# Kernel tuning notes

Measured on AMD Instinct MI355X. Metric: run time of the kernel, lower is better.

The kernel has to match this reference:

```python
"""Hybrid streaming encoder step, YOCO-style dual path.

Layers 0..N_A-1: RMSNorm -> multi-scale retention (RetNet, chunkwise-recurrent, per-token causal) -> residual,
                 RMSNorm -> SwiGLU -> residual.
After layer N_A-1 the residual stream is RMSNorm-ed once and projected to ONE shared K/V (grouped, 4 kv heads)
and per-head log-forget values log f = log_sigmoid(w_f.x + b_f).
Layers N_A..DEPTH-1: RMSNorm -> query proj -> forgetting attention (FoX) over the shared K/V with logit bias
                 F[t]-F[s] (F = cumsum log f), per-token causal, 128-query blocks -> residual; RMSNorm -> SwiGLU -> residual.
Final RMSNorm.

Inputs:
  x_prompt   (BATCH, SEQ, D_MODEL)        first SEQ frames of BATCH new streams (positions 0..SEQ-1)
  x_sample   (DEC_BATCH, DEC_SEQ, D_MODEL) next frames of running streams (positions PAST_LEN..)
  state_ret  (N_A, DEC_BATCH, RET_HEADS, RET_DK, RET_DV)   retention state per A layer
  cache_k    (DEC_BATCH, PAST_LEN, FOX_KV_HEADS, FOX_HD)   shared keys
  cache_v    (DEC_BATCH, PAST_LEN, FOX_KV_HEADS, FOX_HD)   shared values
  cache_logf (DEC_BATCH, PAST_LEN, FOX_HEADS)              shared per-row log-forget values
  then weights.
Output tuple:
  (y_prompt (BATCH,SEQ,D), y_sample (DEC_BATCH,DEC_SEQ,D),
   ret_state_prompt (N_A,BATCH,H,DK,DV), k_prompt (BATCH,SEQ,KVH,HD), v_prompt (BATCH,SEQ,KVH,HD),
   logf_prompt (BATCH,SEQ,FOX_HEADS),
   ret_state_sample (N_A,DEC_BATCH,H,DK,DV), k_sample (DEC_BATCH,DEC_SEQ,KVH,HD), v_sample (DEC_BATCH,DEC_SEQ,KVH,HD),
   logf_sample (DEC_BATCH,DEC_SEQ,FOX_HEADS))
"""
import jax, jax.numpy as jnp
from jax import lax

D_MODEL = 2048
BATCH = 4
SEQ = 8192
DEPTH = 2
DEC_BATCH = 8
DEC_SEQ = 32
PAST_LEN = 1024

CHUNK = 64
N_A = DEPTH // 2
N_B = DEPTH - N_A
RET_HEADS = 8
RET_DK = D_MODEL // RET_HEADS
RET_DV = 2 * D_MODEL // RET_HEADS
RET_QK = RET_HEADS * RET_DK
RET_V = RET_HEADS * RET_DV
ROPE_BASE = 10000.0
FOX_HEADS = 16
FOX_HD = D_MODEL // FOX_HEADS
FOX_KV_HEADS = 4
FOX_GROUP = FOX_HEADS // FOX_KV_HEADS
Q_BLOCK = 128
D_FF = -(-8 * D_MODEL // (3 * 256)) * 256
NORM_EPS = 1e-6
GN_EPS = 1e-5


F32 = jnp.float32


def _rmsnorm(x, g):
    x32 = x.astype(F32)
    y = x32 * lax.rsqrt(jnp.mean(x32 * x32, axis=-1, keepdims=True) + NORM_EPS)
    return (y * g.astype(F32)).astype(x.dtype)


def _swiglu(xn, wg, wu, wd):
    return (jax.nn.silu(xn @ wg) * (xn @ wu)) @ wd


def _rope(x, pos):
    half = x.shape[-1] // 2
    inv = ROPE_BASE ** (-jnp.arange(half, dtype=F32) / half)
    ang = pos.astype(F32)[:, None] * inv[None, :]
    cos = jnp.cos(ang)[None, :, None, :]
    sin = jnp.sin(ang)[None, :, None, :]
    x1, x2 = x[..., :half], x[..., half:]
    return jnp.concatenate([x1 * cos - x2 * sin, x1 * sin + x2 * cos], axis=-1)


def _log_gamma():
    return jnp.log(1.0 - jnp.exp2(-5.0 - jnp.arange(RET_HEADS, dtype=F32)))


def _ret_chunk(S, q, k, v, lg):
    c = q.shape[1]
    idx = jnp.arange(c, dtype=F32)
    diff = idx[:, None] - idx[None, :]
    dmask = jnp.where(diff >= 0, jnp.exp(lg[:, None, None] * jnp.maximum(diff, 0.0)), 0.0)
    scores = jnp.einsum('blhd,bmhd->bhlm', q, k) * dmask[None]
    inner = jnp.einsum('bhlm,bmhe->blhe', scores, v)
    cross = jnp.einsum('blhd,bhde->blhe', q, S) * jnp.exp(lg[None, :] * (idx[:, None] + 1.0))[None, :, :, None]
    kw = jnp.exp(lg[None, :] * (c - 1.0 - idx)[:, None])
    S_new = jnp.exp(lg * c)[None, :, None, None] * S + jnp.einsum('blhd,blhe->bhde', k * kw[None, :, :, None], v)
    return S_new, inner + cross


def _retention(xn, S0, pos, w_in, w_o):
    B, L, _ = xn.shape
    proj = xn @ w_in
    q, k, v, g = jnp.split(proj, [RET_QK, 2 * RET_QK, 2 * RET_QK + RET_V], axis=-1)
    q = _rope(q.reshape(B, L, RET_HEADS, RET_DK).astype(F32), pos)
    k = _rope(k.reshape(B, L, RET_HEADS, RET_DK).astype(F32), pos) * (RET_DK ** -0.5)
    v = v.reshape(B, L, RET_HEADS, RET_DV).astype(F32)
    c = min(CHUNK, L)
    n = L // c
    def to_chunks(t):
        return t.reshape(B, n, c, *t.shape[2:]).swapaxes(0, 1)
    lg = _log_gamma()
    S_fin, o = lax.scan(lambda S, xs: _ret_chunk(S, xs[0], xs[1], xs[2], lg), S0.astype(F32),
                        (to_chunks(q), to_chunks(k), to_chunks(v)))
    o = o.swapaxes(0, 1).reshape(B, L, RET_HEADS, RET_DV)
    mu = jnp.mean(o, axis=-1, keepdims=True)
    var = jnp.mean(jnp.square(o - mu), axis=-1, keepdims=True)
    o = (o - mu) * lax.rsqrt(var + GN_EPS)
    o = o.reshape(B, L, RET_V) * jax.nn.silu(g.astype(F32))
    return o.astype(xn.dtype) @ w_o, S_fin


def _shared_kv(h, norm_kv, w_k, w_v, w_f, b_f):
    B, L, _ = h.shape
    hn = _rmsnorm(h, norm_kv)
    k = (hn @ w_k).reshape(B, L, FOX_KV_HEADS, FOX_HD)
    v = (hn @ w_v).reshape(B, L, FOX_KV_HEADS, FOX_HD)
    logf = jax.nn.log_sigmoid((hn @ w_f).astype(F32) + b_f.astype(F32))
    return k, v, logf


def _fox_block(q, fq, qpos, k, v, fk, kpos):
    s = jnp.einsum('bqkgd,bskd->bkgqs', q, k).astype(F32) * (FOX_HD ** -0.5)
    s = s + jnp.transpose(fq, (0, 2, 3, 1))[..., None] - jnp.transpose(fk, (0, 2, 3, 1))[..., None, :]
    mask = kpos[None, :] <= qpos[:, None]
    p = jax.nn.softmax(jnp.where(mask, s, -jnp.inf), axis=-1)
    return jnp.einsum('bkgqs,bskd->bqkgd', p.astype(v.dtype), v)


def _fox(xn, k, v, F, q_start, w_q, w_o):
    B, Lq, _ = xn.shape
    Lk = k.shape[1]
    q = (xn @ w_q).reshape(B, Lq, FOX_KV_HEADS, FOX_GROUP, FOX_HD)
    Fk = F.reshape(B, Lk, FOX_KV_HEADS, FOX_GROUP)
    Fq = Fk[:, q_start:]
    kpos = jnp.arange(Lk)
    qpos = q_start + jnp.arange(Lq)
    qblk = min(Q_BLOCK, Lq)
    nb = Lq // qblk
    def blocks(t):
        return t.reshape(B, nb, qblk, *t.shape[2:]).swapaxes(0, 1)
    o = lax.map(lambda a: _fox_block(a[0], a[1], a[2], k, v, Fk, kpos),
                (blocks(q), blocks(Fq), qpos.reshape(nb, qblk)))
    o = o.swapaxes(0, 1).reshape(B, Lq, FOX_HEADS * FOX_HD)
    return o @ w_o


def setup_inputs(seed: int = 0) -> dict:
    key = jax.random.key(seed)
    ks = jax.random.split(key, 24)
    def w(k, shape, fan_in):
        return jax.random.normal(k, shape, F32) * (fan_in ** -0.5)
    def gain(k, shape):
        return 1.0 + 0.02 * jax.random.normal(k, shape, F32)
    return {
        'x_prompt': jax.random.normal(ks[0], (BATCH, SEQ, D_MODEL), F32),
        'x_sample': jax.random.normal(ks[1], (DEC_BATCH, DEC_SEQ, D_MODEL), F32),
        'state_ret': 0.5 * jax.random.normal(ks[2], (N_A, DEC_BATCH, RET_HEADS, RET_DK, RET_DV), F32),
        'cache_k': jax.random.normal(ks[3], (DEC_BATCH, PAST_LEN, FOX_KV_HEADS, FOX_HD), F32),
        'cache_v': jax.random.normal(ks[4], (DEC_BATCH, PAST_LEN, FOX_KV_HEADS, FOX_HD), F32),
        'cache_logf': jax.nn.log_sigmoid(4.0 + jax.random.normal(ks[5], (DEC_BATCH, PAST_LEN, FOX_HEADS), F32)),
        'norm_mix': gain(ks[6], (DEPTH, D_MODEL)),
        'norm_ffn': gain(ks[7], (DEPTH, D_MODEL)),
        'norm_kv': gain(ks[8], (D_MODEL,)),
        'norm_final': gain(ks[9], (D_MODEL,)),
        'w_ret_in': w(ks[10], (N_A, D_MODEL, 2 * RET_QK + 2 * RET_V), D_MODEL),
        'w_ret_o': w(ks[11], (N_A, RET_V, D_MODEL), RET_V),
        'w_kv_k': w(ks[12], (D_MODEL, FOX_KV_HEADS * FOX_HD), D_MODEL),
        'w_kv_v': w(ks[13], (D_MODEL, FOX_KV_HEADS * FOX_HD), D_MODEL),
        'w_kv_f': w(ks[14], (D_MODEL, FOX_HEADS), D_MODEL),
        'b_kv_f': jnp.linspace(1.0, 6.0, FOX_HEADS, dtype=F32) + 0.1 * jax.random.normal(ks[15], (FOX_HEADS,), F32),
        'w_fox_q': w(ks[16], (N_B, D_MODEL, FOX_HEADS * FOX_HD), D_MODEL),
        'w_fox_o': w(ks[17], (N_B, FOX_HEADS * FOX_HD, D_MODEL), FOX_HEADS * FOX_HD),
        'w_ffn_gate': w(ks[18], (DEPTH, D_MODEL, D_FF), D_MODEL),
        'w_ffn_up': w(ks[19], (DEPTH, D_MODEL, D_FF), D_MODEL),
        'w_ffn_down': w(ks[20], (DEPTH, D_FF, D_MODEL), D_FF),
    }


def reference(x_prompt, x_sample, state_ret, cache_k, cache_v, cache_logf, norm_mix, norm_ffn, norm_kv,
              norm_final, w_ret_in, w_ret_o, w_kv_k, w_kv_v, w_kv_f, b_kv_f, w_fox_q, w_fox_o,
              w_ffn_gate, w_ffn_up, w_ffn_down):
    Bp, Lp, _ = x_prompt.shape
    Ls = x_sample.shape[1]
    past = cache_k.shape[1]
    pos_p = jnp.arange(Lp)
    pos_s = past + jnp.arange(Ls)
    hp, hs = x_prompt, x_sample
    S_p_list, S_s_list = [], []
    for layer in range(DEPTH):
        if layer < N_A:
            S0p = jnp.zeros((Bp, RET_HEADS, RET_DK, RET_DV), F32)
            yp, Sp = _retention(_rmsnorm(hp, norm_mix[layer]), S0p, pos_p, w_ret_in[layer], w_ret_o[layer])
            ys, Ss = _retention(_rmsnorm(hs, norm_mix[layer]), state_ret[layer], pos_s, w_ret_in[layer], w_ret_o[layer])
            S_p_list.append(Sp)
            S_s_list.append(Ss)
        else:
            if layer == N_A:
                k_p, v_p, lf_p = _shared_kv(hp, norm_kv, w_kv_k, w_kv_v, w_kv_f, b_kv_f)
                k_s, v_s, lf_s = _shared_kv(hs, norm_kv, w_kv_k, w_kv_v, w_kv_f, b_kv_f)
                F_p = jnp.cumsum(lf_p, axis=1)
                k_all = jnp.concatenate([cache_k.astype(k_s.dtype), k_s], axis=1)
                v_all = jnp.concatenate([cache_v.astype(v_s.dtype), v_s], axis=1)
                F_s = jnp.cumsum(jnp.concatenate([cache_logf.astype(F32), lf_s], axis=1), axis=1)
            j = layer - N_A
            yp = _fox(_rmsnorm(hp, norm_mix[layer]), k_p, v_p, F_p, 0, w_fox_q[j], w_fox_o[j])
            ys = _fox(_rmsnorm(hs, norm_mix[layer]), k_all, v_all, F_s, past, w_fox_q[j], w_fox_o[j])
        hp = hp + yp
        hs = hs + ys
        hp = hp + _swiglu(_rmsnorm(hp, norm_ffn[layer]), w_ffn_gate[layer], w_ffn_up[layer], w_ffn_down[layer])
        hs = hs + _swiglu(_rmsnorm(hs, norm_ffn[layer]), w_ffn_gate[layer], w_ffn_up[layer], w_ffn_down[layer])
    y_prompt = _rmsnorm(hp, norm_final)
    y_sample = _rmsnorm(hs, norm_final)
    ret_state_prompt = jnp.stack(S_p_list, axis=0)
    ret_state_sample = jnp.stack(S_s_list, axis=0)
    return (y_prompt, y_sample, ret_state_prompt, k_p, v_p, lf_p, ret_state_sample, k_s, v_s, lf_s)
```

## Files before the change

### kernel.hip

```cpp
#include <hip/hip_runtime.h>
#include <hip/hip_cooperative_groups.h>
#include <cstdio>
#include <cstdint>
namespace cg = cooperative_groups;
__device__ __forceinline__ int opaque_tid() { int t = threadIdx.x; asm volatile("" : "+v"(t)); return t; }
namespace pg8 {
#define PG8_LAS __attribute__((address_space(3)))
typedef unsigned short bf16_t;
typedef short bf16x8 __attribute__((ext_vector_type(8)));
typedef float f32x4 __attribute__((ext_vector_type(4)));
typedef unsigned u32x4 __attribute__((ext_vector_type(4)));
constexpr int BM = 256, BK = 64, HALF = 128, HTB = HALF * BK * 2  , STAGE_BYTES = 8 * HTB, NXCD = 8, WGM = 4;

__host__ __device__ __forceinline__ int lds_byte(int r, int c) { const int st = (r >> 4) * 2 + (c >> 5), rr = r & 15, cc = c & 31, ob = rr * 64 + cc * 2; return st * 1024 + (ob ^ (((ob >> 9) & 1) << 5)); }
__host__ __device__ __forceinline__ void stage_rc(int b, int& R, int& C) { const int st = b / 1024, sb = b % 1024, swz = sb ^ (((sb >> 9) & 1) << 5); R = (st >> 1) * 16 + swz / 64; C = (st & 1) * 32 + (swz % 64) / 2; }
__host__ __device__ __forceinline__ int perm32(int rho) { const int n = rho >> 4, i = rho & 15; return 8 * (i >> 2) + 4 * n + (i & 3); }

struct Unit { int pm, pn; };
struct Gemm { const bf16_t* A; const bf16_t* Bt; int M, N, K, lda; };

struct StaticOrder {
    int nM, nN, nwg, G, c;
    __host__ __device__ void init(int M, int N, int G_, int c_) { nM = M / BM; nN = N / BM; nwg = nM * nN; G = G_; c = c_; }
    __host__ __device__ bool next(int i, Unit& u) const {
// ... 119 lines not shown
#undef PG8_STAGE
#undef PG8_LDA
#undef PG8_LDB
#undef PG8_MMA
#undef PG8_WAIT_V
#undef PG8_WAIT_L
#undef PG8_BAR
#undef PG8_SCHED
}
}
constexpr int DM = 2048, TP = 32768, TSMP = 256, TALL = 33024, SEQ = 8192, NPROJ = 12288, DFF = 5632, PASTL = 1024, LKS = 1056;
constexpr size_t PJ_Q = 0, PJ_K = (size_t)TALL * 2048, PJ_V = (size_t)TALL * 4096, PJ_G = (size_t)TALL * 8192;
__device__ __forceinline__ size_t hrow(int row, int h) { return row < TP ? ((size_t)((row >> 13) * 8 + h) << 13) + (row & 8191) : (size_t)262144 + (size_t)((((row - TP) >> 5) * 8 + h) << 5) + ((row - TP) & 31); }
#define GAS __attribute__((address_space(1)))
#define LAS __attribute__((address_space(3)))
typedef unsigned short bf16_t;
typedef float f32x4 __attribute__((ext_vector_type(4)));
typedef unsigned u32x4 __attribute__((ext_vector_type(4)));
typedef unsigned u32x2 __attribute__((ext_vector_type(2)));
typedef short bf16x8 __attribute__((ext_vector_type(8)));
typedef short s16x4 __attribute__((ext_vector_type(4)));

namespace pg8 {
__device__ __forceinline__ float silu_f(float g) { return g * __builtin_amdgcn_rcpf(1.0f + __builtin_amdgcn_exp2f(-1.4426950408889634f * g)); }
struct EpiBf16P {
    static constexpr bool PERM = true, AFTER_DRAIN = false;
    bf16_t* O; int ldc;
    __device__ __forceinline__ void operator()(const f32x4 (&acc)[2][2][4][2], const Unit& u, int wr, int wc, int fr, int fq) const {
        const int row0 = u.pm * BM + wr * 64 + fr, col0 = u.pn * BM + wc * 32 + 8 * fq;
#pragma unroll
        for (int ai = 0; ai < 2; ++ai)
#pragma unroll
            for (int m = 0; m < 4; ++m) { bf16_t* rowp = O + (size_t)(row0 + ai * HALF + m * 16) * ldc + col0;
#pragma unroll
                for (int bj = 0; bj < 2; ++bj) { const f32x4 v0 = acc[ai][bj][m][0], v1 = acc[ai][bj][m][1];
                    u32x4 w; w.x = cvt_pk_bf16(v0[0], v0[1]); w.y = cvt_pk_bf16(v0[2], v0[3]); w.z = cvt_pk_bf16(v1[0], v1[1]); w.w = cvt_pk_bf16(v1[2], v1[3]);
                    *(u32x4*)(rowp + bj * HALF) = w; } }
    }
};
struct EpiRetIn {
    static constexpr bool PERM = true, AFTER_DRAIN = false;
    bf16_t* O; const float* cosT; const float* sinT;
    __device__ __forceinline__ void operator()(const f32x4 (&acc)[2][2][4][2], const Unit& u, int wr, int wc, int fr, int fq) const {
        const int row0 = u.pm * BM + wr * 64 + fr, cl = wc * 32 + 8 * fq;
        if (u.pn < 16) {
            const bool isk = u.pn >= 8; const int h = u.pn & 7;
            const float lg2 = __log2f(1.0f - exp2f(-5.0f - (float)h));
#pragma unroll
            for (int ai = 0; ai < 2; ++ai) {
                f32x4 cs[4][4]; float scv[4];
#pragma unroll
                for (int m = 0; m < 4; ++m) {
                    const int row = row0 + ai * HALF + m * 16; int pos, l;
                    if (row < TP) { pos = row & (SEQ - 1); l = row & 63; } else { const int s = (row - TP) & 31; pos = PASTL + s; l = s; }
                    scv[m] = isk ? exp2f(-lg2 * (float)l) * 0.0625f : exp2f(lg2 * (float)l);
                    const float* cp = cosT + (size_t)pos * 128 + cl; const float* sp = sinT + (size_t)pos * 128 + cl;
                    cs[m][0] = *(const f32x4*)cp; cs[m][1] = *(const f32x4*)(cp + 4); cs[m][2] = *(const f32x4*)sp; cs[m][3] = *(const f32x4*)(sp + 4); }
#pragma unroll
                for (int m = 0; m < 4; ++m) {
                    const int row = row0 + ai * HALF + m * 16; const float sc = scv[m];
                    const f32x4 c0 = cs[m][0], c1 = cs[m][1], s0 = cs[m][2], s1 = cs[m][3];
                    const f32x4 x1a = acc[ai][0][m][0], x1b = acc[ai][0][m][1], x2a = acc[ai][1][m][0], x2b = acc[ai][1][m][1];
                    const f32x4 o1a = (x1a * c0 - x2a * s0) * sc, o1b = (x1b * c1 - x2b * s1) * sc, o2a = (x1a * s0 + x2a * c0) * sc, o2b = (x1b * s1 + x2b * c1) * sc;
                    bf16_t* rowp = O + (isk ? PJ_K : PJ_Q) + hrow(row, h) * 256 + cl;
                    u32x4 w; w.x = cvt_pk_bf16(o1a[0], o1a[1]); w.y = cvt_pk_bf16(o1a[2], o1a[3]); w.z = cvt_pk_bf16(o1b[0], o1b[1]); w.w = cvt_pk_bf16(o1b[2], o1b[3]);
                    *(u32x4*)rowp = w;
                    w.x = cvt_pk_bf16(o2a[0], o2a[1]); w.y = cvt_pk_bf16(o2a[2], o2a[3]); w.z = cvt_pk_bf16(o2b[0], o2b[1]); w.w = cvt_pk_bf16(o2b[2], o2b[3]);
                    *(u32x4*)(rowp + HALF) = w; }
                asm volatile("" ::: "memory"); }
        } else {
            const bool isv = u.pn < 32; const int hv = (u.pn - 16) >> 1, e0 = ((u.pn - 16) & 1) * 256 + cl;
#pragma unroll
            for (int ai = 0; ai < 2; ++ai)
#pragma unroll
                for (int m = 0; m < 4; ++m) { const int row = row0 + ai * HALF + m * 16;
                    bf16_t* rowp = isv ? O + PJ_V + hrow(row, hv) * 512 + e0 : O + PJ_G + (size_t)row * 4096 + (u.pn - 32) * BM + cl;
#pragma unroll
                    for (int bj = 0; bj < 2; ++bj) { const f32x4 v0 = acc[ai][bj][m][0], v1 = acc[ai][bj][m][1];
                        u32x4 w; w.x = cvt_pk_bf16(v0[0], v0[1]); w.y = cvt_pk_bf16(v0[2], v0[3]); w.z = cvt_pk_bf16(v1[0], v1[1]); w.w = cvt_pk_bf16(v1[2], v1[3]);
                        *(u32x4*)(rowp + bj * HALF) = w; } }
        }
    }
};
struct EpiRes {
    static constexpr bool PERM = false, AFTER_DRAIN = false;
    const float* baseP; const float* baseS; float* out; bf16_t* hb; float* ssq;
    __device__ __forceinline__ void operator()(const f32x4 (&acc)[2][2][4][2], const Unit& u, int wr, int wc, int fr, int fq) const {
        const int row0 = u.pm * BM + wr * 64 + fr, col0 = u.pn * BM + wc * 32 + 4 * fq;
#pragma unroll
        for (int ai = 0; ai < 2; ++ai) {
            f32x4 bv[4][2][2];
#pragma unroll
            for (int m = 0; m < 4; ++m) { const int row = row0 + ai * HALF + m * 16;
                const float* b = (row < TP ? baseP + (size_t)row * DM : baseS + (size_t)(row - TP) * DM) + col0;
#pragma unroll
                for (int bj = 0; bj < 2; ++bj)
#pragma unroll
                    for (int n = 0; n < 2; ++n) bv[m][bj][n] = *(const f32x4*)(b + bj * HALF + n * 16); }
#pragma unroll
            for (int m = 0; m < 4; ++m) { const int row = row0 + ai * HALF + m * 16; float* o = out + (size_t)row * DM + col0; float ss = 0.f;
#pragma unroll
                for (int bj = 0; bj < 2; ++bj)
#pragma unroll
                    for (int n = 0; n < 2; ++n) { const f32x4 v = bv[m][bj][n] + acc[ai][bj][m][n]; if (out) *(f32x4*)(o + bj * HALF + n * 16) = v;
                        if (hb) { u32x2 w; w.x = cvt_pk_bf16(v[0], v[1]); w.y = cvt_pk_bf16(v[2], v[3]); *(u32x2*)(hb + (size_t)row * DM + col0 + bj * HALF + n * 16) = w; }
                        ss += (v[0] * v[0] + v[1] * v[1]) + (v[2] * v[2] + v[3] * v[3]); }
                if (ssq) { ss += __shfl_xor(ss, 16); ss += __shfl_xor(ss, 32);
                    if (fq == 0) (void)__hip_atomic_fetch_add(ssq + row, ss, __ATOMIC_RELAXED, __HIP_MEMORY_SCOPE_AGENT); } }
            asm volatile("" ::: "memory"); }
    }
};
struct EpiSwiglu {
    static constexpr bool PERM = true, AFTER_DRAIN = false;
    bf16_t* O; const float* ssq;
    __device__ __forceinline__ void operator()(const f32x4 (&acc)[2][2][4][2], const Unit& u, int wr, int wc, int fr, int fq) const {
        const int row0 = u.pm * BM + wr * 64 + fr, col0 = u.pn * HALF + wc * 32 + 8 * fq;
        float rs[2][4];
#pragma unroll
        for (int ai = 0; ai < 2; ++ai)
#pragma unroll
            for (int m = 0; m < 4; ++m) rs[ai][m] = ssq[row0 + ai * HALF + m * 16];
#pragma unroll
        for (int ai = 0; ai < 2; ++ai)
#pragma unroll
            for (int m = 0; m < 4; ++m) { bf16_t* rowp = O + (size_t)(row0 + ai * HALF + m * 16) * DFF + col0; const float r = 1.0f / sqrtf(rs[ai][m] * (1.f / DM) + 1e-6f);
                const f32x4 g0 = acc[ai][0][m][0] * r, g1 = acc[ai][0][m][1] * r, u0 = acc[ai][1][m][0] * r, u1 = acc[ai][1][m][1] * r;
                f32x4 a0, a1;
#pragma unroll
                for (int j = 0; j < 4; ++j) { a0[j] = silu_f(g0[j]) * u0[j]; a1[j] = silu_f(g1[j]) * u1[j]; }
                u32x4 w; w.x = cvt_pk_bf16(a0[0], a0[1]); w.y = cvt_pk_bf16(a0[2], a0[3]); w.z = cvt_pk_bf16(a1[0], a1[1]); w.w = cvt_pk_bf16(a1[2], a1[3]);
                *(u32x4*)rowp = w; }
    }
};
struct EpiKVFQ {
    static constexpr bool PERM = false, AFTER_DRAIN = false;
    float* kP; float* vP; float* lfP; float* kS; float* vS; float* lfS; bf16_t* KB; bf16_t* VB; bf16_t* KALL; bf16_t* VALL; bf16_t* QB; const float* bf; const float* ssq;
    __device__ __forceinline__ void operator()(const f32x4 (&acc)[2][2][4][2], const Unit& u, int wr, int wc, int fr, int fq) const {
        const int row0 = u.pm * BM + wr * 64 + fr;
        float rs[2][4];
#pragma unroll
        for (int ai = 0; ai < 2; ++ai)
#pragma unroll
            for (int m = 0; m < 4; ++m) rs[ai][m] = 1.0f / sqrtf(ssq[row0 + ai * HALF + m * 16] * (1.f / DM) + 1e-6f);
        if (u.pn >= 5) {
            const int col0 = (u.pn - 5) * BM + wc * 32 + 4 * fq;
#pragma unroll
            for (int ai = 0; ai < 2; ++ai)
#pragma unroll
                for (int m = 0; m < 4; ++m) { bf16_t* bo = QB + (size_t)(row0 + ai * HALF + m * 16) * DM + col0;
#pragma unroll
                    for (int bj = 0; bj < 2; ++bj)
#pragma unroll
                        for (int n = 0; n < 2; ++n) { const f32x4 v = acc[ai][bj][m][n] * rs[ai][m]; u32x2 w; w.x = cvt_pk_bf16(v[0], v[1]); w.y = cvt_pk_bf16(v[2], v[3]); *(u32x2*)(bo + bj * HALF + n * 16) = w; } }
        } else if (u.pn < 4) {
            const bool isv = u.pn >= 2; const int col0 = (u.pn & 1) * BM + wc * 32 + 4 * fq;
            float* fP = isv ? vP : kP; float* fS = isv ? vS : kS; bf16_t* bP = isv ? VB : KB; bf16_t* bA = isv ? VALL : KALL;
#pragma unroll
            for (int ai = 0; ai < 2; ++ai)
#pragma unroll
                for (int m = 0; m < 4; ++m) { const int row = row0 + ai * HALF + m * 16; float* fo; bf16_t* bo;
                    if (row < TP) { fo = fP + (size_t)row * 512 + col0; bo = bP + (size_t)row * 512 + col0; }
                    else { const int r2 = row - TP; fo = fS + (size_t)r2 * 512 + col0; bo = bA + ((size_t)(r2 >> 5) * LKS + PASTL + (r2 & 31)) * 512 + col0; }
#pragma unroll
                    for (int bj = 0; bj < 2; ++bj)
#pragma unroll
                        for (int n = 0; n < 2; ++n) { const f32x4 v = acc[ai][bj][m][n] * rs[ai][m]; *(f32x4*)(fo + bj * HALF + n * 16) = v;
                            u32x2 w; w.x = cvt_pk_bf16(v[0], v[1]); w.y = cvt_pk_bf16(v[2], v[3]); *(u32x2*)(bo + bj * HALF + n * 16) = w; } }
        } else if (wc == 0) {
            const f32x4 bb = *(const f32x4*)(bf + 4 * fq);
#pragma unroll
            for (int ai = 0; ai < 2; ++ai)
#pragma unroll
                for (int m = 0; m < 4; ++m) { const int row = row0 + ai * HALF + m * 16; const f32x4 z = acc[ai][0][m][0] * rs[ai][m] + bb; f32x4 r;
#pragma unroll
                    for (int j = 0; j < 4; ++j) r[j] = fminf(z[j], 0.f) - log1pf(__expf(-fabsf(z[j])));
                    float* o = row < TP ? lfP + (size_t)row * 16 : lfS + (size_t)(row - TP) * 16; *(f32x4*)(o + 4 * fq) = r; }
        }
    }
};
}
namespace fox {
enum { ORDER_NATURAL = 0, ORDER_REVERSED = 1, ORDER_PAIRED = 2, ORDER_XCD = 4 };
constexpr int D = 128, QS = 2048, KS = 512, OS = 2048;
constexpr float THR = 8.f;
constexpr bool WSKIP = false;
constexpr float SCALE = 0.08838834764831845f;
constexpr int NW = 8, QBLK = 32, KVBLK = 64, QB = NW * QBLK;
constexpr int SHM_V = KVBLK * D * 2, SHM_K = KVBLK * D * 2;
constexpr int LDS_BYTES = 2 * SHM_V + 2 * SHM_K + NW * 64 * 4 + 2 * 64 * 4;
typedef unsigned short bf16;
typedef short bf16x8 __attribute__((ext_vector_type(8)));
// ... 548 lines not shown
    PH_IDS; unsigned char* ws = WSP;
    bf16_t* WIN = (bf16_t*)(ws + WS_WIN); bf16_t* WKVF = (bf16_t*)(ws + WS_WKVF);
    LAS float* scr = (LAS float*)(lds + wave * 16384);
    constexpr int I0 = 32 * 384;
    for (int it = gw; it < I0; it += NGW) tr_plain(INF(10), DM, NPROJ, WIN, 0, scr, it, lane);
    { const float* wf = INF(14); const float* nkv = INF(8);
      for (size_t i = gt; i < (size_t)256 * DM; i += NGT) { const int r = (int)(i >> 11), k = (int)(i & 2047); WKVF[(size_t)(1024 + r) * DM + k] = r < 16 ? (bf16_t)(pk2(wf[k * 16 + r] * nkv[k], 0.f) & 0xffffu) : (bf16_t)0; }
      float* ssq = (float*)(ws + WS_SSQ); for (size_t i = gt; i < (size_t)4 * TALL; i += NGT) ssq[i] = 0.f; }
    { float* COS = (float*)(ws + WS_COS); float* SIN = (float*)(ws + WS_SIN);
      for (size_t i = gt; i < (size_t)SEQ * 128; i += NGT) { const int pos = (int)(i >> 7), d = (int)(i & 127);
        const float inv = exp2f(-(float)d * (13.287712379549449f / 128.f));
        const double rev = (double)pos * (double)inv * 0.15915494309189535; const float fr = (float)(rev - __builtin_floor(rev));
        COS[i] = __builtin_amdgcn_cosf(fr); SIN[i] = __builtin_amdgcn_sinf(fr); } }
    { const float* x_p = INF(0); const float* x_s = INF(1); const float* nm = INF(6); bf16_t* XN0 = (bf16_t*)OUTP;
      for (int m = gw; m < TALL; m += NGW) rms_row<0>(m < TP ? x_p + (size_t)m * DM : x_s + (size_t)(m - TP) * DM, nm, XN0 + (size_t)m * DM, nullptr, nullptr, nullptr, lane); }
}
template <int JOB> __device__ __forceinline__ void ph_conv(LAS unsigned char* lds) {
    const int tid = opaque_tid(), lane = tid & 63, wave = __builtin_amdgcn_readfirstlane(tid >> 6);
    const int G = gridDim.x, first = G > 160 ? (JOB == 1 ? 48 : JOB == 3 ? 141 : 44) : 0;
    if ((int)blockIdx.x < first) return;
    const int gw = ((int)blockIdx.x - first) * NWAVES + wave, NGW = (G - first) * NWAVES;
    unsigned char* ws = WSP; LAS float* scr = (LAS float*)(lds + wave * 16384);
    constexpr int IG = 32 * 176, ID = 88 * 64, IQ = 32 * 64, IK = 32 * 16;
    if (JOB == 1) {
        bf16_t* WRO = (bf16_t*)(ws + WS_WRO); bf16_t* WGU0 = (bf16_t*)(ws + WS_WGU0);
        for (int it = gw; it < 64 * 64 + 2 * IG; it += NGW) { int r = it;
            if (r < 64 * 64) { tr_plain(INF(11), 4096, DM, WRO, 0, scr, r, lane); continue; } r -= 64 * 64;
            if (r < IG) { tr_gu(INF(18), WGU0, 0, scr, r, lane, INF(7)); continue; } r -= IG;
            tr_gu(INF(19), WGU0, 1, scr, r, lane, INF(7)); }
    } else if (JOB == 2) {
        bf16_t* WDN0 = (bf16_t*)(ws + WS_WDN0); bf16_t* WGU1 = (bf16_t*)(ws + WS_WGU1); bf16_t* WO = (bf16_t*)(ws + WS_WO); bf16_t* WKVF = (bf16_t*)(ws + WS_WKVF);
        for (int it = gw; it < ID + 2 * IQ + 2 * IK + IG; it += NGW) { int r = it;
            if (r < ID) { tr_plain(INF(20), DFF, DM, WDN0, 0, scr, r, lane); continue; } r -= ID;
            if (r < IQ) { tr_plain(INF(16), DM, DM, WKVF, 1280, scr, r, lane, INF(6) + DM); continue; } r -= IQ;
            if (r < IK) { tr_plain(INF(12), DM, 512, WKVF, 0, scr, r, lane, INF(8)); continue; } r -= IK;
            if (r < IK) { tr_plain(INF(13), DM, 512, WKVF, 512, scr, r, lane, INF(8)); continue; } r -= IK;
            if (r < IQ) { tr_plain(INF(17), DM, DM, WO, 0, scr, r, lane); continue; } r -= IQ;
            tr_gu(INF(18) + (size_t)DM * DFF, WGU1, 0, scr, r, lane, INF(7) + DM); }
    } else if (JOB == 3) {
        bf16_t* WGU1 = (bf16_t*)(ws + WS_WGU1);
        for (int it = gw; it < IG; it += NGW) tr_gu(INF(19) + (size_t)DM * DFF, WGU1, 1, scr, it, lane, INF(7) + DM);
    } else {
        bf16_t* WDN1 = (bf16_t*)(ws + WS_WDN1);
        for (int it = gw; it < ID; it += NGW) tr_plain(INF(20) + (size_t)DFF * DM, DFF, DM, WDN1, 0, scr, it, lane);
    }
}
__device__ __forceinline__ void ph_retin(LAS unsigned char* lds) {
    unsigned char* ws = WSP;
    pg8::Gemm g{(const bf16_t*)OUTP, (const bf16_t*)(ws + WS_WIN), TALL, NPROJ, DM, DM}; pg8::StaticOrder S; S.init(TALL, NPROJ, (int)gridDim.x, (int)blockIdx.x);
    pg8::EpiRetIn E{(bf16_t*)(ws + WS_BIG), (const float*)(ws + WS_COS), (const float*)(ws + WS_SIN)};
    pg8::gemm_phase<pg8::EpiRetIn, pg8::StaticOrder, true, true>(lds, g, S, E);
}
__device__ __forceinline__ void ph_retention(LAS unsigned char* lds) {
    const int G = gridDim.x;
    for (int it = blockIdx.x; it < 256; it += G) { const int bh = (it & 7) * 4 + (it >> 6), es = (it >> 3) & 7, b = bh >> 3, h = bh & 7;
        ret::ret_item((LAS char*)lds, (const bf16_t*)BIGP, (size_t)(b * 8 + h) * SEQ, (bf16_t*)OUTP, 128, 64, h, es, nullptr, OUTP + OUT_SP + (size_t)(b * 8 + h) * 256 * 512); }
    for (int it = blockIdx.x; it < 512; it += G) { const int bh = (it & 7) * 8 + (it >> 6), es = (it >> 3) & 7, b = bh >> 3, h = bh & 7;
        ret::ret_item((LAS char*)lds, (const bf16_t*)BIGP, (size_t)262144 + (size_t)(b * 8 + h) * 32, (bf16_t*)OUTP, 1, 32, h, es, INF(2) + (size_t)(b * 8 + h) * 256 * 512, OUTP + OUT_SS + (size_t)(b * 8 + h) * 256 * 512); }
}
__device__ __forceinline__ void ph_groupnorm() {
    PH_IDS; bf16_t* PROJ = (bf16_t*)BIGP; const bf16_t* OB = (const bf16_t*)OUTP;
    for (int it0 = gw * 4; it0 < TALL * 8; it0 += NGW * 4) {
        u32x4 ovv[4], gvv[4];
#pragma unroll
        for (int q = 0; q < 4; ++q) { const int it = it0 + q, row = it >> 3, h = it & 7;
            ovv[q] = *(const u32x4*)(OB + hrow(row, h) * 512 + lane * 8); gvv[q] = *(const u32x4*)(PROJ + PJ_G + (size_t)row * 4096 + h * 512 + lane * 8); }
#pragma unroll
        for (int q = 0; q < 4; ++q) { const int it = it0 + q, row = it >> 3, h = it & 7; const u32x4 ov = ovv[q], gv = gvv[q];
            bf16_t* op = PROJ + PJ_G + (size_t)row * 4096 + h * 512 + lane * 8;
            float o[8], g[8]; const unsigned ow[4] = {ov.x, ov.y, ov.z, ov.w}, gwd[4] = {gv.x, gv.y, gv.z, gv.w};
#pragma unroll
            for (int j = 0; j < 4; ++j) { o[2 * j] = __uint_as_float(ow[j] << 16); o[2 * j + 1] = __uint_as_float(ow[j] & 0xffff0000u); g[2 * j] = __uint_as_float(gwd[j] << 16); g[2 * j + 1] = __uint_as_float(gwd[j] & 0xffff0000u); }
            float s = 0.f;
#pragma unroll
            for (int j = 0; j < 8; ++j) s += o[j];
            const float mu = wave_sum(s) * (1.f / 512.f); float qq = 0.f;
#pragma unroll
            for (int j = 0; j < 8; ++j) { o[j] -= mu; qq += o[j] * o[j]; }
            const float rstd = 1.0f / sqrtf(wave_sum(qq) * (1.f / 512.f) + 1e-5f);
#pragma unroll
            for (int j = 0; j < 8; ++j) o[j] = o[j] * rstd * pg8::silu_f(g[j]);
            u32x4 w; w.x = pk2(o[0], o[1]); w.y = pk2(o[2], o[3]); w.z = pk2(o[4], o[5]); w.w = pk2(o[6], o[7]); *(u32x4*)op = w; } }
}
template <bool FIRST, int MROWS = TALL, bool NOF32 = false> __device__ __forceinline__ void ph_res_gemm(LAS unsigned char* lds, unsigned char* a_ptr, size_t w_off, int K, int lda, bf16_t* hb, int ssq_idx) {
    unsigned char* ws = WSP; float* Hres = OUTP + OUT_Y;
    pg8::Gemm g{(const bf16_t*)a_ptr, (const bf16_t*)(ws + w_off), MROWS, DM, K, lda}; pg8::StaticOrder S; S.init(MROWS, DM, (int)gridDim.x, (int)blockIdx.x);
    pg8::EpiRes E{FIRST ? INF(0) : Hres, FIRST ? INF(1) : Hres + (size_t)TP * DM, NOF32 ? (float*)nullptr : Hres, hb, ssq_idx >= 0 ? (float*)(ws + WS_SSQ) + (size_t)ssq_idx * TALL : nullptr};
    pg8::gemm_phase<pg8::EpiRes, pg8::StaticOrder, true, true>(lds, g, S, E);
}
template <bool FIRST = false, bool NOF32 = false> __device__ __forceinline__ void ph_sample_res(const unsigned char* a_ptr, int lda, size_t w_off, int K, bf16_t* hb, int ssq_idx) {
    const int tid = opaque_tid(), lane = tid & 63, wave = __builtin_amdgcn_readfirstlane(tid >> 6), fr = lane & 15, fq = lane >> 4;
    unsigned char* ws = WSP; float* Hs = OUTP + OUT_Y + (size_t)TP * DM;
    const bf16_t* A = (const bf16_t*)a_ptr; const bf16_t* Wt = (const bf16_t*)(ws + w_off);
    float* ssq = ssq_idx >= 0 ? (float*)(ws + WS_SSQ) + (size_t)ssq_idx * TALL + TP : nullptr;
    for (int it = blockIdx.x; it < 256; it += gridDim.x) {
        const int n0 = (it >> 1) * 16, row = (it & 1) * 128 + 16 * wave + fr;
        const bf16_t* bp = Wt + (size_t)(n0 + fr) * K + 8 * fq; const bf16_t* ap = A + (size_t)row * lda + 8 * fq;
        f32x4 acc = {0.f, 0.f, 0.f, 0.f};
        bf16x8 bA[8], aA[8], bB[8], aB[8];
#define SR_LOAD(B_, A_, kk) do { _Pragma("unroll") for (int s_ = 0; s_ < 8; ++s_) { B_[s_] = *(const bf16x8*)(bp + (kk) + 32 * s_); A_[s_] = *(const bf16x8*)(ap + (kk) + 32 * s_); } } while (0)
#define SR_MMA(B_, A_) do { _Pragma("unroll") for (int s_ = 0; s_ < 8; ++s_) acc = __builtin_amdgcn_mfma_f32_16x16x32_bf16(B_[s_], A_[s_], acc, 0, 0, 0); } while (0)
        SR_LOAD(bA, aA, 0);
        for (int k0 = 0; k0 < K; k0 += 512) {
            SR_LOAD(bB, aB, k0 + 256);
            SR_MMA(bA, aA);
            if (k0 + 512 < K) SR_LOAD(bA, aA, k0 + 512);
            SR_MMA(bB, aB);
        }
#undef SR_LOAD
#undef SR_MMA
        float* o = Hs + (size_t)row * DM + n0 + 4 * fq;
        const f32x4 v = (FIRST ? *(const f32x4*)(INF(1) + (size_t)row * DM + n0 + 4 * fq) : *(const f32x4*)o) + acc; if (!NOF32) *(f32x4*)o = v;
        if (hb) { u32x2 w; w.x = pk2(v[0], v[1]); w.y = pk2(v[2], v[3]); *(u32x2*)(hb + (size_t)(TP + row) * DM + n0 + 4 * fq) = w; }
        if (ssq) { float ss = (v[0] * v[0] + v[1] * v[1]) + (v[2] * v[2] + v[3] * v[3]); ss += __shfl_xor(ss, 16); ss += __shfl_xor(ss, 32);
            if (fq == 0) (void)__hip_atomic_fetch_add(ssq + row, ss, __ATOMIC_RELAXED, __HIP_MEMORY_SCOPE_AGENT); }
    }
}
template <int MODE> __device__ __forceinline__ void ph_rms(const float* g1, size_t o1_off, const float* g2, size_t o2_off) {
    PH_IDS; float* Hres = OUTP + OUT_Y; unsigned char* ws = WSP;
    for (int m = gw; m < TALL; m += NGW) rms_row<MODE>(Hres + (size_t)m * DM, g1, (bf16_t*)(ws + o1_off) + (size_t)m * DM, g2, (bf16_t*)(ws + o2_off) + (size_t)m * DM, Hres + (size_t)m * DM, lane);
}
__device__ __forceinline__ void ph_cache_cvt() {
    PH_IDS; const float* cache_k = INF(3); const float* cache_v = INF(4); bf16_t* KALL = (bf16_t*)(BIGP + BIG_KALL); bf16_t* VALL = (bf16_t*)(BIGP + BIG_VALL);
    for (size_t i = gt; i < (size_t)8 * PASTL * 512 / 4; i += NGT) { const size_t e = i * 4, b = e / ((size_t)PASTL * 512), r = e % ((size_t)PASTL * 512);
        const f32x4 kv = *(const f32x4*)(cache_k + e), vv = *(const f32x4*)(cache_v + e); u32x2 w; w.x = pk2(kv.x, kv.y); w.y = pk2(kv.z, kv.w); *(u32x2*)(KALL + b * LKS * 512 + r) = w;
        w.x = pk2(vv.x, vv.y); w.y = pk2(vv.z, vv.w); *(u32x2*)(VALL + b * LKS * 512 + r) = w; }
}
__device__ __forceinline__ void ph_kvfq(LAS unsigned char* lds) {
    unsigned char* ws = WSP; unsigned char* big = ws + WS_BIG; float* out = OUTP;
    pg8::Gemm g{(const bf16_t*)(big + BIG_XN), (const bf16_t*)(ws + WS_WKVF), TALL, 3328, DM, DM}; pg8::StaticOrder S; S.init(TALL, 3328, (int)gridDim.x, (int)blockIdx.x);
    pg8::EpiKVFQ E{out + OUT_KP, out + OUT_VP, out + OUT_LFP, out + OUT_KS, out + OUT_VS, out + OUT_LFS, (bf16_t*)(big + BIG_KB), (bf16_t*)(big + BIG_VB), (bf16_t*)(big + BIG_KALL), (bf16_t*)(big + BIG_VALL),
                    (bf16_t*)(big + BIG_ACT), INF(15), (const float*)(ws + WS_SSQ) + (size_t)1 * TALL};
    pg8::gemm_phase<pg8::EpiKVFQ, pg8::StaticOrder, true, true>(lds, g, S, E);
}
__device__ __forceinline__ void ph_cumsum(LAS unsigned char* lds) {
    PH_IDS; const float* cache_lf = INF(5); const float* out = OUTP; float* FB = (float*)(WSP + WS_FB); float* FS = (float*)(WSP + WS_FS);
    for (int it = blockIdx.x; it < 64 + 128; it += G) {
        LAS float* wtot = (LAS float*)lds;
        const bool smp = it >= 64; const int bh = smp ? it - 64 : it, b = bh >> 4, h = bh & 15, Ls = smp ? LKS : SEQ, per = smp ? 3 : 16, j0 = tid * per;
        float v[16]; float s = 0.f;
#pragma unroll
        for (int i = 0; i < 16; ++i) { const int j = j0 + i; float x = 0.f;
            if (i < per && j < Ls) x = smp ? (j < PASTL ? cache_lf[((size_t)b * PASTL + j) * 16 + h] : out[OUT_LFS + ((size_t)b * 32 + (j - PASTL)) * 16 + h]) : out[OUT_LFP + ((size_t)b * SEQ + j) * 16 + h];
            s += x; v[i] = s; }
        float inc = s;
#pragma unroll
        for (int o = 1; o < 64; o <<= 1) { const float t = __shfl_up(inc, o); if (lane >= o) inc += t; }
        if (lane == 63) wtot[wave] = inc;
        __syncthreads();
        float base = inc - s;
        for (int w = 0; w < wave; ++w) base += wtot[w];
#pragma unroll
        for (int i = 0; i < 16; ++i) { const int j = j0 + i; if (i < per && j < Ls) { const float F = base + v[i];
            if (smp) FS[(size_t)bh * LKS + j] = F; else FB[(size_t)bh * SEQ + j] = -F * 11.313708498984761f; } }
        __syncthreads();
    }
}
__device__ __forceinline__ void ph_attn(unsigned char* lds_raw) {
    unsigned char* ws = WSP; unsigned char* big = ws + WS_BIG;
    fox::attn_phase((char*)lds_raw, (const bf16_t*)(big + BIG_ACT), (const bf16_t*)(big + BIG_KB), (const bf16_t*)(big + BIG_VB), (bf16_t*)(big + BIG_XN), (const float*)(ws + WS_FB));
}
__device__ __forceinline__ void ph_sattn(LAS unsigned char* lds) {
    unsigned char* ws = WSP; unsigned char* big = ws + WS_BIG;
    sample_attn((LAS char*)lds, (const bf16_t*)(big + BIG_ACT), (const bf16_t*)(big + BIG_KALL), (const bf16_t*)(big + BIG_VALL), (const float*)(ws + WS_FS), (bf16_t*)(big + BIG_XN));
}
__device__ __forceinline__ void ph_gateup(LAS unsigned char* lds, const unsigned char* a_ptr, size_t w_off, int ssq_idx) {
    unsigned char* ws = WSP; unsigned char* big = ws + WS_BIG;
    pg8::Gemm g{(const bf16_t*)a_ptr, (const bf16_t*)(ws + w_off), TALL, 2 * DFF, DM, DM}; pg8::StaticOrder S; S.init(TALL, 2 * DFF, (int)gridDim.x, (int)blockIdx.x);
    pg8::EpiSwiglu E{(bf16_t*)(big + BIG_ACT), (const float*)(ws + WS_SSQ) + (size_t)ssq_idx * TALL};
    pg8::gemm_phase<pg8::EpiSwiglu, pg8::StaticOrder, true, true>(lds, g, S, E);
}

__device__ __forceinline__ void ph_final() {
    PH_IDS; const bf16_t* H4 = (const bf16_t*)(BIGP + BIG_XN); const float* ssq = (const float*)(WSP + WS_SSQ) + (size_t)3 * TALL; const float* g = INF(9); float* Y = OUTP + OUT_Y;
    for (int m = gw; m < TALL; m += NGW) {
        const u32x4* hr = (const u32x4*)(H4 + (size_t)m * DM); u32x4 hv[4];
#pragma unroll
        for (int j = 0; j < 4; ++j) hv[j] = hr[64 * j + lane];
        const float rs = 1.0f / sqrtf(ssq[m] * (1.f / DM) + 1e-6f);
#pragma unroll
        for (int j = 0; j < 4; ++j) { const int c0 = (64 * j + lane) * 8; const f32x4 g0 = *(const f32x4*)(g + c0), g1 = *(const f32x4*)(g + c0 + 4);
            f32x4 y0, y1; y0.x = __uint_as_float(hv[j].x << 16); y0.y = __uint_as_float(hv[j].x & 0xffff0000u); y0.z = __uint_as_float(hv[j].y << 16); y0.w = __uint_as_float(hv[j].y & 0xffff0000u);
            y1.x = __uint_as_float(hv[j].z << 16); y1.y = __uint_as_float(hv[j].z & 0xffff0000u); y1.z = __uint_as_float(hv[j].w << 16); y1.w = __uint_as_float(hv[j].w & 0xffff0000u);
            *(f32x4*)(Y + (size_t)m * DM + c0) = y0 * rs * g0; *(f32x4*)(Y + (size_t)m * DM + c0 + 4) = y1 * rs * g1; } }
}
__global__ void __launch_bounds__(NWAVES * 64, 2) yoco_fwd(Params P) {
    extern __shared__ __attribute__((aligned(16))) unsigned char lds_raw[];
    cg::grid_group grid = cg::this_grid();
    LAS unsigned char* lds = (LAS unsigned char*)lds_raw;
    volatile LAS unsigned* bst = (volatile LAS unsigned*)(lds + 148480);
    if (opaque_tid() < 2) bst[opaque_tid()] = 0u;
    __syncthreads();
    const XcdBarrier xbar = xcd_barrier_post((unsigned*)(WSP + WS_BAR), bst);
#define GSYNC() xcd_barrier(xbar)
    ph_prologue(lds);                                                                                   GSYNC();
    if (WSP == nullptr) grid.sync();
    ph_retin(lds); ph_conv<1>(lds);                                                                                      GSYNC();
    ph_retention(lds);                                                                                  GSYNC();
    ph_groupnorm();                                                                                     GSYNC();
    ph_res_gemm<true, TP>(lds, BIGP + PJ_G * 2, WS_WRO, 4096, 4096, (bf16_t*)(OUTP + OUT_KP), 0); ph_sample_res<true>(BIGP + (PJ_G + (size_t)TP * 4096) * 2, 4096, WS_WRO, 4096, (bf16_t*)(OUTP + OUT_KP), 0);   GSYNC();
    ph_gateup(lds, (const unsigned char*)(OUTP + OUT_KP), WS_WGU0, 0); ph_conv<2>(lds);                                  GSYNC();
    ph_res_gemm<false, TP>(lds, BIGP + BIG_ACT, WS_WDN0, DFF, DFF, (bf16_t*)(BIGP + BIG_XN), 1); ph_sample_res(BIGP + BIG_ACT + (size_t)TP * DFF * 2, DFF, WS_WDN0, DFF, (bf16_t*)(BIGP + BIG_XN), 1); ph_cache_cvt();   GSYNC();
    ph_kvfq(lds); ph_conv<3>(lds);                                                                                       GSYNC();
    ph_cumsum(lds);                                                                                     GSYNC();
    ph_attn(lds_raw); __syncthreads(); ph_sattn(lds);                                                   GSYNC();
    ph_res_gemm<false, TP>(lds, BIGP + BIG_XN, WS_WO, DM, DM, (bf16_t*)(BIGP + BIG_HKV), 2); ph_sample_res(BIGP + BIG_XN + (size_t)TP * DM * 2, DM, WS_WO, DM, (bf16_t*)(BIGP + BIG_HKV), 2);   GSYNC();
    ph_gateup(lds, BIGP + BIG_HKV, WS_WGU1, 2); ph_conv<4>(lds);                                                         GSYNC();
    ph_res_gemm<false, TP, true>(lds, BIGP + BIG_ACT, WS_WDN1, DFF, DFF, (bf16_t*)(BIGP + BIG_XN), 3); ph_sample_res<false, true>(BIGP + BIG_ACT + (size_t)TP * DFF * 2, DFF, WS_WDN1, DFF, (bf16_t*)(BIGP + BIG_XN), 3);   GSYNC();
    ph_final();
}

extern "C" void kernel_launch(void* const* d_in, const int* in_sizes, int n_in, void* d_out, int out_size, void* d_ws, size_t ws_size, hipStream_t stream) {
    static int grid = 0;
    if (grid == 0) {
        if (n_in != 21 || ws_size < WS_END) { fprintf(stderr, "kernel_launch: unexpected n_in %d / ws_size %zu (need %zu)\n", n_in, ws_size, (size_t)WS_END); grid = -1; return; }
        int dev = 0, cus = 0, per_cu = 0;
        (void)hipGetDevice(&dev); (void)hipDeviceGetAttribute(&cus, hipDeviceAttributeMultiprocessorCount, dev);
        if (hipFuncSetAttribute((const void*)yoco_fwd, hipFuncAttributeMaxDynamicSharedMemorySize, LDS_BYTES) != hipSuccess) { fprintf(stderr, "kernel_launch: hipFuncSetAttribute failed\n"); grid = -1; return; }
        if (hipOccupancyMaxActiveBlocksPerMultiprocessor(&per_cu, (const void*)yoco_fwd, NWAVES * 64, LDS_BYTES) != hipSuccess || per_cu < 1) { fprintf(stderr, "kernel_launch: occupancy query says %d\n", per_cu); per_cu = 1; }
        (void)hipGetLastError();
        grid = cus > 0 ? cus : 256;
    }
    if (grid < 0) return;
    if (hipMemsetAsync((char*)d_ws + WS_BAR, 0, XCD_BAR_WORDS * 4, stream) != hipSuccess) { fprintf(stderr, "kernel_launch: memset of the barrier words failed\n"); return; }
    Params p{};
    for (int i = 0; i < 21; ++i) p.in[i] = (const float*)d_in[i];
    p.out = (float*)d_out; p.ws = (unsigned char*)d_ws;
    void* args[] = {&p};
    hipError_t e = hipLaunchCooperativeKernel((const void*)yoco_fwd, dim3(grid), dim3(NWAVES * 64), args, LDS_BYTES, stream);
    if (e != hipSuccess) fprintf(stderr, "cooperative launch failed: %s (grid %d)\n", hipGetErrorString(e), grid);
}
```

Before: 9.686 ms.

## Carry residual stream in bf16 instead of fp32 between residual GEMMs

The residual GEMM epilogues stop writing an fp32 copy of the hidden state. They read the residual base from the bf16 copy written by the previous stage instead. To make this work, attention output is moved into the output buffer so the bf16 buffers can be reused, which rewires buffers across several phases. The goal is to cut global-memory traffic in the epilogues. The cost is accumulating the residual in bf16, which loses precision.

```diff
diff --git a/kernel.hip b/kernel.hip
--- a/kernel.hip
+++ b/kernel.hip
@@ -225,9 +225,9 @@
         }
     }
 };
-struct EpiRes {
+template <bool BASEBF> struct EpiRes {
     static constexpr bool PERM = false, AFTER_DRAIN = false;
-    const float* baseP; const float* baseS; float* out; bf16_t* hb; float* ssq;
+    const float* baseP; const float* baseS; const bf16_t* baseH; bf16_t* hb; float* ssq;
     __device__ __forceinline__ void operator()(const f32x4 (&acc)[2][2][4][2], const Unit& u, int wr, int wc, int fr, int fq) const {
         const int row0 = u.pm * BM + wr * 64 + fr, col0 = u.pn * BM + wc * 32 + 4 * fq;
 #pragma unroll
@@ -235,21 +235,27 @@
             f32x4 bv[4][2][2];
 #pragma unroll
             for (int m = 0; m < 4; ++m) { const int row = row0 + ai * HALF + m * 16;
-                const float* b = (row < TP ? baseP + (size_t)row * DM : baseS + (size_t)(row - TP) * DM) + col0;
+                if (BASEBF) { const bf16_t* b = baseH + (size_t)row * DM + col0;
+#pragma unroll
+                    for (int bj = 0; bj < 2; ++bj)
+#pragma unroll
+                        for (int n = 0; n < 2; ++n) { const u32x2 t = *(const u32x2*)(b + bj * HALF + n * 16);
+                            bv[m][bj][n] = (f32x4){__uint_as_float(t.x << 16), __uint_as_float(t.x & 0xffff0000u), __uint_as_float(t.y << 16), __uint_as_float(t.y & 0xffff0000u)}; } }
+                else { const float* b = (row < TP ? baseP + (size_t)row * DM : baseS + (size_t)(row - TP) * DM) + col0;
+#pragma unroll
+                    for (int bj = 0; bj < 2; ++bj)
+#pragma unroll
+                        for (int n = 0; n < 2; ++n) bv[m][bj][n] = *(const f32x4*)(b + bj * HALF + n * 16); } }
+#pragma unroll
+            for (int m = 0; m < 4; ++m) { const int row = row0 + ai * HALF + m * 16; float ss = 0.f;
 #pragma unroll
                 for (int bj = 0; bj < 2; ++bj)
 #pragma unroll
-                    for (int n = 0; n < 2; ++n) bv[m][bj][n] = *(const f32x4*)(b + bj * HALF + n * 16); }
-#pragma unroll
-            for (int m = 0; m < 4; ++m) { const int row = row0 + ai * HALF + m * 16; float* o = out + (size_t)row * DM + col0; float ss = 0.f;
-#pragma unroll
-                for (int bj = 0; bj < 2; ++bj)
-#pragma unroll
-                    for (int n = 0; n < 2; ++n) { const f32x4 v = bv[m][bj][n] + acc[ai][bj][m][n]; if (out) *(f32x4*)(o + bj * HALF + n * 16) = v;
-                        if (hb) { u32x2 w; w.x = cvt_pk_bf16(v[0], v[1]); w.y = cvt_pk_bf16(v[2], v[3]); *(u32x2*)(hb + (size_t)row * DM + col0 + bj * HALF + n * 16) = w; }
+                    for (int n = 0; n < 2; ++n) { const f32x4 v = bv[m][bj][n] + acc[ai][bj][m][n];
+                        u32x2 w; w.x = cvt_pk_bf16(v[0], v[1]); w.y = cvt_pk_bf16(v[2], v[3]); *(u32x2*)(hb + (size_t)row * DM + col0 + bj * HALF + n * 16) = w;
                         ss += (v[0] * v[0] + v[1] * v[1]) + (v[2] * v[2] + v[3] * v[3]); }
-                if (ssq) { ss += __shfl_xor(ss, 16); ss += __shfl_xor(ss, 32);
-                    if (fq == 0) (void)__hip_atomic_fetch_add(ssq + row, ss, __ATOMIC_RELAXED, __HIP_MEMORY_SCOPE_AGENT); } }
+                ss += __shfl_xor(ss, 16); ss += __shfl_xor(ss, 32);
+                if (fq == 0) (void)__hip_atomic_fetch_add(ssq + row, ss, __ATOMIC_RELAXED, __HIP_MEMORY_SCOPE_AGENT); }
             asm volatile("" ::: "memory"); }
     }
 };
@@ -964,17 +970,17 @@
             for (int j = 0; j < 8; ++j) o[j] = o[j] * rstd * pg8::silu_f(g[j]);
             u32x4 w; w.x = pk2(o[0], o[1]); w.y = pk2(o[2], o[3]); w.z = pk2(o[4], o[5]); w.w = pk2(o[6], o[7]); *(u32x4*)op = w; } }
 }
-template <bool FIRST, int MROWS = TALL, bool NOF32 = false> __device__ __forceinline__ void ph_res_gemm(LAS unsigned char* lds, unsigned char* a_ptr, size_t w_off, int K, int lda, bf16_t* hb, int ssq_idx) {
-    unsigned char* ws = WSP; float* Hres = OUTP + OUT_Y;
+template <bool FIRST, int MROWS = TALL> __device__ __forceinline__ void ph_res_gemm(LAS unsigned char* lds, unsigned char* a_ptr, size_t w_off, int K, int lda, const bf16_t* base_h, bf16_t* hb, int ssq_idx) {
+    unsigned char* ws = WSP;
     pg8::Gemm g{(const bf16_t*)a_ptr, (const bf16_t*)(ws + w_off), MROWS, DM, K, lda}; pg8::StaticOrder S; S.init(MROWS, DM, (int)gridDim.x, (int)blockIdx.x);
-    pg8::EpiRes E{FIRST ? INF(0) : Hres, FIRST ? INF(1) : Hres + (size_t)TP * DM, NOF32 ? (float*)nullptr : Hres, hb, ssq_idx >= 0 ? (float*)(ws + WS_SSQ) + (size_t)ssq_idx * TALL : nullptr};
-    pg8::gemm_phase<pg8::EpiRes, pg8::StaticOrder, true, true>(lds, g, S, E);
-}
-template <bool FIRST = false, bool NOF32 = false> __device__ __forceinline__ void ph_sample_res(const unsigned char* a_ptr, int lda, size_t w_off, int K, bf16_t* hb, int ssq_idx) {
+    pg8::EpiRes<!FIRST> E{FIRST ? INF(0) : nullptr, FIRST ? INF(1) : nullptr, base_h, hb, (float*)(ws + WS_SSQ) + (size_t)ssq_idx * TALL};
+    pg8::gemm_phase<pg8::EpiRes<!FIRST>, pg8::StaticOrder, true, true>(lds, g, S, E);
+}
+template <bool FIRST = false> __device__ __forceinline__ void ph_sample_res(const unsigned char* a_ptr, int lda, size_t w_off, int K, const bf16_t* base_h, bf16_t* hb, int ssq_idx) {
     const int tid = opaque_tid(), lane = tid & 63, wave = __builtin_amdgcn_readfirstlane(tid >> 6), fr = lane & 15, fq = lane >> 4;
-    unsigned char* ws = WSP; float* Hs = OUTP + OUT_Y + (size_t)TP * DM;
+    unsigned char* ws = WSP;
     const bf16_t* A = (const bf16_t*)a_ptr; const bf16_t* Wt = (const bf16_t*)(ws + w_off);
-    float* ssq = ssq_idx >= 0 ? (float*)(ws + WS_SSQ) + (size_t)ssq_idx * TALL + TP : nullptr;
+    float* ssq = (float*)(ws + WS_SSQ) + (size_t)ssq_idx * TALL + TP;
     for (int it = blockIdx.x; it < 256; it += gridDim.x) {
         const int n0 = (it >> 1) * 16, row = (it & 1) * 128 + 16 * wave + fr;
         const bf16_t* bp = Wt + (size_t)(n0 + fr) * K + 8 * fq; const bf16_t* ap = A + (size_t)row * lda + 8 * fq;
@@ -991,10 +997,12 @@
         }
 #undef SR_LOAD
 #undef SR_MMA
-        float* o = Hs + (size_t)row * DM + n0 + 4 * fq;
-        const f32x4 v = (FIRST ? *(const f32x4*)(INF(1) + (size_t)row * DM + n0 + 4 * fq) : *(const f32x4*)o) + acc; if (!NOF32) *(f32x4*)o = v;
-        if (hb) { u32x2 w; w.x = pk2(v[0], v[1]); w.y = pk2(v[2], v[3]); *(u32x2*)(hb + (size_t)(TP + row) * DM + n0 + 4 * fq) = w; }
-        if (ssq) { float ss = (v[0] * v[0] + v[1] * v[1]) + (v[2] * v[2] + v[3] * v[3]); ss += __shfl_xor(ss, 16); ss += __shfl_xor(ss, 32);
+        f32x4 bvv;
+        if (FIRST) bvv = *(const f32x4*)(INF(1) + (size_t)row * DM + n0 + 4 * fq);
+        else { const u32x2 t = *(const u32x2*)(base_h + (size_t)(TP + row) * DM + n0 + 4 * fq); bvv = (f32x4){__uint_as_float(t.x << 16), __uint_as_float(t.x & 0xffff0000u), __uint_as_float(t.y << 16), __uint_as_float(t.y & 0xffff0000u)}; }
+        const f32x4 v = bvv + acc;
+        { u32x2 w; w.x = pk2(v[0], v[1]); w.y = pk2(v[2], v[3]); *(u32x2*)(hb + (size_t)(TP + row) * DM + n0 + 4 * fq) = w; }
+        { float ss = (v[0] * v[0] + v[1] * v[1]) + (v[2] * v[2] + v[3] * v[3]); ss += __shfl_xor(ss, 16); ss += __shfl_xor(ss, 32);
             if (fq == 0) (void)__hip_atomic_fetch_add(ssq + row, ss, __ATOMIC_RELAXED, __HIP_MEMORY_SCOPE_AGENT); }
     }
 }
@@ -1040,11 +1048,11 @@
 }
 __device__ __forceinline__ void ph_attn(unsigned char* lds_raw) {
     unsigned char* ws = WSP; unsigned char* big = ws + WS_BIG;
-    fox::attn_phase((char*)lds_raw, (const bf16_t*)(big + BIG_ACT), (const bf16_t*)(big + BIG_KB), (const bf16_t*)(big + BIG_VB), (bf16_t*)(big + BIG_XN), (const float*)(ws + WS_FB));
+    fox::attn_phase((char*)lds_raw, (const bf16_t*)(big + BIG_ACT), (const bf16_t*)(big + BIG_KB), (const bf16_t*)(big + BIG_VB), (bf16_t*)OUTP  , (const float*)(ws + WS_FB));
 }
 __device__ __forceinline__ void ph_sattn(LAS unsigned char* lds) {
     unsigned char* ws = WSP; unsigned char* big = ws + WS_BIG;
-    sample_attn((LAS char*)lds, (const bf16_t*)(big + BIG_ACT), (const bf16_t*)(big + BIG_KALL), (const bf16_t*)(big + BIG_VALL), (const float*)(ws + WS_FS), (bf16_t*)(big + BIG_XN));
+    sample_attn((LAS char*)lds, (const bf16_t*)(big + BIG_ACT), (const bf16_t*)(big + BIG_KALL), (const bf16_t*)(big + BIG_VALL), (const float*)(ws + WS_FS), (bf16_t*)OUTP);
 }
 __device__ __forceinline__ void ph_gateup(LAS unsigned char* lds, const unsigned char* a_ptr, size_t w_off, int ssq_idx) {
     unsigned char* ws = WSP; unsigned char* big = ws + WS_BIG;
@@ -1080,15 +1088,15 @@
     ph_retin(lds); ph_conv<1>(lds);                                                                                      GSYNC();
     ph_retention(lds);                                                                                  GSYNC();
     ph_groupnorm();                                                                                     GSYNC();
-    ph_res_gemm<true, TP>(lds, BIGP + PJ_G * 2, WS_WRO, 4096, 4096, (bf16_t*)(OUTP + OUT_KP), 0); ph_sample_res<true>(BIGP + (PJ_G + (size_t)TP * 4096) * 2, 4096, WS_WRO, 4096, (bf16_t*)(OUTP + OUT_KP), 0);   GSYNC();
+    ph_res_gemm<true, TP>(lds, BIGP + PJ_G * 2, WS_WRO, 4096, 4096, nullptr, (bf16_t*)(OUTP + OUT_KP), 0); ph_sample_res<true>(BIGP + (PJ_G + (size_t)TP * 4096) * 2, 4096, WS_WRO, 4096, nullptr, (bf16_t*)(OUTP + OUT_KP), 0);   GSYNC();
     ph_gateup(lds, (const unsigned char*)(OUTP + OUT_KP), WS_WGU0, 0); ph_conv<2>(lds);                                  GSYNC();
-    ph_res_gemm<false, TP>(lds, BIGP + BIG_ACT, WS_WDN0, DFF, DFF, (bf16_t*)(BIGP + BIG_XN), 1); ph_sample_res(BIGP + BIG_ACT + (size_t)TP * DFF * 2, DFF, WS_WDN0, DFF, (bf16_t*)(BIGP + BIG_XN), 1); ph_cache_cvt();   GSYNC();
+    ph_res_gemm<false, TP>(lds, BIGP + BIG_ACT, WS_WDN0, DFF, DFF, (const bf16_t*)(OUTP + OUT_KP), (bf16_t*)(BIGP + BIG_XN), 1); ph_sample_res(BIGP + BIG_ACT + (size_t)TP * DFF * 2, DFF, WS_WDN0, DFF, (const bf16_t*)(OUTP + OUT_KP), (bf16_t*)(BIGP + BIG_XN), 1); ph_cache_cvt();   GSYNC();
     ph_kvfq(lds); ph_conv<3>(lds);                                                                                       GSYNC();
     ph_cumsum(lds);                                                                                     GSYNC();
     ph_attn(lds_raw); __syncthreads(); ph_sattn(lds);                                                   GSYNC();
-    ph_res_gemm<false, TP>(lds, BIGP + BIG_XN, WS_WO, DM, DM, (bf16_t*)(BIGP + BIG_HKV), 2); ph_sample_res(BIGP + BIG_XN + (size_t)TP * DM * 2, DM, WS_WO, DM, (bf16_t*)(BIGP + BIG_HKV), 2);   GSYNC();
+    ph_res_gemm<false, TP>(lds, (unsigned char*)OUTP, WS_WO, DM, DM, (const bf16_t*)(BIGP + BIG_XN), (bf16_t*)(BIGP + BIG_HKV), 2); ph_sample_res((const unsigned char*)OUTP + (size_t)TP * DM * 2, DM, WS_WO, DM, (const bf16_t*)(BIGP + BIG_XN), (bf16_t*)(BIGP + BIG_HKV), 2);   GSYNC();
     ph_gateup(lds, BIGP + BIG_HKV, WS_WGU1, 2); ph_conv<4>(lds);                                                         GSYNC();
-    ph_res_gemm<false, TP, true>(lds, BIGP + BIG_ACT, WS_WDN1, DFF, DFF, (bf16_t*)(BIGP + BIG_XN), 3); ph_sample_res<false, true>(BIGP + BIG_ACT + (size_t)TP * DFF * 2, DFF, WS_WDN1, DFF, (bf16_t*)(BIGP + BIG_XN), 3);   GSYNC();
+    ph_res_gemm<false, TP>(lds, BIGP + BIG_ACT, WS_WDN1, DFF, DFF, (const bf16_t*)(BIGP + BIG_HKV), (bf16_t*)(BIGP + BIG_XN), 3); ph_sample_res(BIGP + BIG_ACT + (size_t)TP * DFF * 2, DFF, WS_WDN1, DFF, (const bf16_t*)(BIGP + BIG_HKV), (bf16_t*)(BIGP + BIG_XN), 3);   GSYNC();
     ph_final();
 }
 
```

Measured after the change: 9.557 ms. No clear change (-1.3%).
